# Kernel tuning notes

Measured on AMD Instinct MI355X. Metric: run time of the kernel, lower is better.

Reference implementation:

```python
import math
import jax, jax.numpy as jnp
from jax import lax
import numpy as np

D_MODEL = 1024
BATCH = 8
SEQ = 4096
DEPTH = 4

CTX_LEN = 256
GRID_W = 64
HEAD_DIM = 64
A_HEADS = 8
A_KV_HEADS = 2
A_GROUP = A_HEADS // A_KV_HEADS
A_WINDOW = 128
A_BLOCK = 128
B_HEADS = 4
NA_ROWS = 8
NA_COLS = 16
NA_QCOLS = 16
C_HEADS = 4
C_Q_RANK = 256
C_KV_RANK = 128
C_NOPE = 64
C_ROPE = 32
C_V = 64
C_BLOCK = 128
MIX_WIDTH = A_HEADS * HEAD_DIM + B_HEADS * HEAD_DIM + C_HEADS * C_V
IN_WIDTHS = (A_HEADS * HEAD_DIM, A_KV_HEADS * HEAD_DIM, A_KV_HEADS * HEAD_DIM,
             B_HEADS * HEAD_DIM, B_HEADS * HEAD_DIM, B_HEADS * HEAD_DIM,
             C_Q_RANK, C_KV_RANK, C_ROPE)
IN_WIDTH = (A_HEADS + 2 * A_KV_HEADS + 3 * B_HEADS) * HEAD_DIM + C_Q_RANK + C_KV_RANK + C_ROPE
D_FF = 4 * D_MODEL
N_MOD = 6
ROPE_BASE = 10000.0
EPS = 1e-6
NEG_INF = -1e30


def rmsnorm(x, g):
    xf = x.astype(jnp.float32)
    y = xf * lax.rsqrt(jnp.mean(jnp.square(xf), axis=-1, keepdims=True) + EPS)
    return (y * g.astype(jnp.float32)).astype(x.dtype)


def modulate(h, shift, scale):
    return h * (1 + scale) + shift


def split_cols(p):
    outs, off = [], 0
    for w in IN_WIDTHS:
        outs.append(p[..., off:off + w])
        off += w
    return outs


def split_heads(t, h):
    return t.reshape(*t.shape[:-1], h, t.shape[-1] // h)


def rope_1d(x, pos):
    half = x.shape[-1] // 2
    freqs = ROPE_BASE ** (-jnp.arange(half, dtype=jnp.float32) / half)
    ang = pos.astype(jnp.float32)[:, None] * freqs
    cos = jnp.cos(ang)[:, None, :].astype(x.dtype)
    sin = jnp.sin(ang)[:, None, :].astype(x.dtype)
    x1, x2 = x[..., :half], x[..., half:]
    return jnp.concatenate([x1 * cos - x2 * sin, x1 * sin + x2 * cos], axis=-1)


def axial_rope(x, row, col):
    n = x.shape[-1] // 2
    return jnp.concatenate([rope_1d(x[..., :n], row), rope_1d(x[..., n:], col)], axis=-1)


def joint_softmax(parts, sink=None):
    parts = [p.astype(jnp.float32) for p in parts]
    m = parts[0].max(axis=-1, keepdims=True)
    for p in parts[1:]:
        m = jnp.maximum(m, p.max(axis=-1, keepdims=True))
    if sink is not None:
        sink = sink.astype(jnp.float32)
        m = jnp.maximum(m, sink)
    exps = [jnp.exp(p - m) for p in parts]
    denom = exps[0].sum(axis=-1, keepdims=True)
    for e in exps[1:]:
        denom = denom + e.sum(axis=-1, keepdims=True)
    if sink is not None:
        denom = denom + jnp.exp(sink - m)
    return [e / denom for e in exps]


def dense_attention(q, k, v, sink=None):
    scale = q.shape[-1] ** -0.5
    s = jnp.einsum('bqhd,bkhd->bhqk', q, k) * scale
    (p,) = joint_softmax([s], None if sink is None else sink[:, None, None])
    return jnp.einsum('bhqk,bkhd->bqhd', p.astype(v.dtype), v)


def windowed_gqa(q, k, v, k_ctx, v_ctx, sink):
    B, S, _, d = q.shape
    nb = S // A_BLOCK
    qb = q.reshape(B, nb, A_BLOCK, A_KV_HEADS, A_GROUP, d)
    pad = ((0, 0), (A_BLOCK, A_BLOCK), (0, 0), (0, 0))

    def band(t):
        tb = jnp.pad(t, pad).reshape(B, nb + 2, A_BLOCK, A_KV_HEADS, d)
        return jnp.concatenate([tb[:, :-2], tb[:, 1:-1], tb[:, 2:]], axis=2)

    kb, vb = band(k), band(v)
    qi = np.arange(A_BLOCK)[:, None]
    ks = np.arange(3 * A_BLOCK)[None, :]
    rel = ks - A_BLOCK - qi
    kpos = (np.arange(nb)[:, None, None] - 1) * A_BLOCK + ks[None]
    mask = (np.abs(rel)[None] <= A_WINDOW) & (kpos >= 0) & (kpos < S)
    scale = d ** -0.5
    s_loc = jnp.einsum('bnqkgd,bnskd->bnkgqs', qb, kb) * scale
    s_loc = jnp.where(mask[None, :, None, None], s_loc.astype(jnp.float32), NEG_INF)
    s_ctx = jnp.einsum('bnqkgd,bckd->bnkgqc', qb, k_ctx) * scale
    p_loc, p_ctx = joint_softmax([s_loc, s_ctx], sink.reshape(A_KV_HEADS, A_GROUP)[:, :, None, None])
    o = (jnp.einsum('bnkgqs,bnskd->bnqkgd', p_loc.astype(v.dtype), vb)
         + jnp.einsum('bnkgqc,bckd->bnqkgd', p_ctx.astype(v.dtype), v_ctx))
    return o.reshape(B, S, A_HEADS * d)


def na_layout(rows):
    kr, kc = min(NA_ROWS, rows), NA_COLS
    qr, qc = math.gcd(rows, NA_ROWS), NA_QCOLS
    krb, kcb = min(qr - 1 + kr, rows), min(qc - 1 + kc, GRID_W)
    nrb, ncb = rows // qr, GRID_W // qc
    q_r = np.arange(nrb)[:, None] * qr + np.arange(qr)[None, :]
    q_c = np.arange(ncb)[:, None] * qc + np.arange(qc)[None, :]
    w_r = np.clip(q_r - kr // 2, 0, rows - kr)
    w_c = np.clip(q_c - kc // 2, 0, GRID_W - kc)
    k_r = np.minimum(w_r[:, 0], rows - krb)[:, None] + np.arange(krb)[None, :]
    k_c = np.minimum(w_c[:, 0], GRID_W - kcb)[:, None] + np.arange(kcb)[None, :]
    qr6 = q_r[:, None, :, None, None, None]
    qc6 = q_c[None, :, None, :, None, None]
    wr6 = w_r[:, None, :, None, None, None]
    wc6 = w_c[None, :, None, :, None, None]
    kr6 = k_r[:, None, None, None, :, None]
    kc6 = k_c[None, :, None, None, None, :]
    shape6 = (nrb, ncb, qr, qc, krb, kcb)

    def flat(a):
        return np.broadcast_to(a, shape6).reshape(nrb, ncb, qr * qc, krb * kcb)

    mask = flat((kr6 >= wr6) & (kr6 < wr6 + kr) & (kc6 >= wc6) & (kc6 < wc6 + kc))
    d_r = flat(np.clip(kr6 - qr6, 1 - NA_ROWS, NA_ROWS - 1) + NA_ROWS - 1)
    d_c = flat(np.clip(kc6 - qc6, 1 - NA_COLS, NA_COLS - 1) + NA_COLS - 1)
    key_tok = (k_r[:, None, :, None] * GRID_W + k_c[None, :, None, :]).reshape(nrb, ncb, krb * kcb)
    return qr, qc, nrb, ncb, mask, d_r, d_c, key_tok


def neighbourhood_attention(q, k, v, k_ctx, v_ctx, rpb):
    B, S, H, d = q.shape
    rows = S // GRID_W
    qr, qc, nrb, ncb, mask, d_r, d_c, key_tok = na_layout(rows)
    qb = q.reshape(B, nrb, qr, ncb, qc, H, d).transpose(0, 1, 3, 2, 4, 5, 6).reshape(B, nrb, ncb, qr * qc, H, d)
    kg = k[:, key_tok]
    vg = v[:, key_tok]
    scale = d ** -0.5
    bias = rpb[:, d_r, d_c].transpose(1, 2, 0, 3, 4)
    s_loc = jnp.einsum('bijqhd,bijkhd->bijhqk', qb, kg) * scale
    s_loc = jnp.where(mask[:, :, None], s_loc.astype(jnp.float32) + bias.astype(jnp.float32), NEG_INF)
    s_ctx = jnp.einsum('bijqhd,bchd->bijhqc', qb, k_ctx) * scale
    p_loc, p_ctx = joint_softmax([s_loc, s_ctx])
    o = (jnp.einsum('bijhqk,bijkhd->bijqhd', p_loc.astype(v.dtype), vg)
         + jnp.einsum('bijhqc,bchd->bijqhd', p_ctx.astype(v.dtype), v_ctx))
    o = o.reshape(B, nrb, ncb, qr, qc, H, d).transpose(0, 1, 3, 2, 4, 5, 6)
    return o.reshape(B, S, H * d)


def mla_q(cq, g, w_uq):
    q = split_heads(rmsnorm(cq, g) @ w_uq, C_HEADS)
    return q[..., :C_NOPE], q[..., C_NOPE:]


def mla_kv(ckv, g, w_ukv):
    kv = split_heads(rmsnorm(ckv, g) @ w_ukv, C_HEADS)
    return kv[..., :C_NOPE], kv[..., C_NOPE:]


def mla_latent(q_nope, q_rope, k_nope, k_rope, v, kn_ctx, kr_ctx, v_ctx):
    B, S, H, _ = q_nope.shape
    kn_all = jnp.concatenate([k_nope, kn_ctx], axis=1)
    kr_all = jnp.concatenate([k_rope, kr_ctx], axis=1)
    v_all = jnp.concatenate([v, v_ctx], axis=1)
    scale = (C_NOPE + C_ROPE) ** -0.5
    nb = S // C_BLOCK

    def block(args):
        qn, qp = args
        s = jnp.einsum('bqhd,bkhd->bhqk', qn, kn_all) + jnp.einsum('bqhr,bkr->bhqk', qp, kr_all)
        (p,) = joint_softmax([s * scale])
        return jnp.einsum('bhqk,bkhd->bqhd', p.astype(v_all.dtype), v_all)

    def to_blocks(t):
        return jnp.moveaxis(t.reshape(B, nb, C_BLOCK, *t.shape[2:]), 1, 0)

    o = lax.map(block, (to_blocks(q_nope), to_blocks(q_rope)))
    return jnp.moveaxis(o, 0, 1).reshape(B, S, H * C_V)


def sq_relu_mlp(h, w1, w2):
    return jnp.square(jax.nn.relu(h @ w1)) @ w2


def setup_inputs(seed: int = 0) -> dict:
    key = jax.random.key(seed)
    ks = jax.random.split(key, 19)

    def nrm(k, shape, s):
        return jax.random.normal(k, shape, jnp.float32) * s

    def gain(k, shape):
        return 1.0 + 0.1 * jax.random.normal(k, shape, jnp.float32)

    return {
        'x': nrm(ks[0], (BATCH, SEQ, D_MODEL), 1.0),
        'c': nrm(ks[1], (BATCH, D_MODEL), 1.0),
        'ctx': nrm(ks[2], (BATCH, CTX_LEN, D_MODEL), 1.0),
        'c_ctx': nrm(ks[3], (D_MODEL,), 1.0),
        'w_ada': nrm(ks[4], (DEPTH, D_MODEL, N_MOD * D_MODEL), 0.5 * D_MODEL ** -0.5),
        'b_ada': nrm(ks[5], (DEPTH, N_MOD * D_MODEL), 0.02),
        'norm1_g': gain(ks[6], (DEPTH, D_MODEL)),
        'norm2_g': gain(ks[7], (DEPTH, D_MODEL)),
        'w_in': nrm(ks[8], (DEPTH, D_MODEL, IN_WIDTH), D_MODEL ** -0.5),
        'attn_sink': nrm(ks[9], (DEPTH, A_HEADS), 0.5),
        'na_rpb': nrm(ks[10], (DEPTH, B_HEADS, 2 * NA_ROWS - 1, 2 * NA_COLS - 1), 0.2),
        'mla_q_norm_g': gain(ks[11], (DEPTH, C_Q_RANK)),
        'mla_w_uq': nrm(ks[12], (DEPTH, C_Q_RANK, C_HEADS * (C_NOPE + C_ROPE)), C_Q_RANK ** -0.5),
        'mla_kv_norm_g': gain(ks[13], (DEPTH, C_KV_RANK)),
        'mla_w_ukv': nrm(ks[14], (DEPTH, C_KV_RANK, C_HEADS * (C_NOPE + C_V)), C_KV_RANK ** -0.5),
        'w_out': nrm(ks[15], (DEPTH, MIX_WIDTH, D_MODEL), MIX_WIDTH ** -0.5),
        'w_mlp_in': nrm(ks[16], (DEPTH, D_MODEL, D_FF), D_MODEL ** -0.5),
        'w_mlp_out': nrm(ks[17], (DEPTH, D_FF, D_MODEL), D_FF ** -0.5),
        'final_norm_g': gain(ks[18], (D_MODEL,)),
    }


def reference(x, c, ctx, c_ctx, w_ada, b_ada, norm1_g, norm2_g, w_in, attn_sink, na_rpb,
              mla_q_norm_g, mla_w_uq, mla_kv_norm_g, mla_w_ukv, w_out, w_mlp_in, w_mlp_out,
              final_norm_g):
    B, S, _ = x.shape
    C = ctx.shape[1]
    tok = jnp.arange(S)
    row, col = tok // GRID_W, tok % GRID_W
    silu_c = jax.nn.silu(c)
    silu_cc = jax.nn.silu(c_ctx)
    for l in range(DEPTH):
        last = l == DEPTH - 1
        mod_x = jnp.split((silu_c @ w_ada[l] + b_ada[l])[:, None, :], N_MOD, axis=-1)
        mod_c = jnp.split(silu_cc @ w_ada[l] + b_ada[l], N_MOD, axis=-1)

        hx = modulate(rmsnorm(x, norm1_g[l]), mod_x[0], mod_x[1])
        hc = modulate(rmsnorm(ctx, norm1_g[l]), mod_c[0], mod_c[1])
        xa_q, xa_k, xa_v, xb_q, xb_k, xb_v, xc_q, xc_kv, xc_kr = split_cols(hx @ w_in[l])
        ca_q, ca_k, ca_v, cb_q, cb_k, cb_v, cc_q, cc_kv, cc_kr = split_cols(hc @ w_in[l])

# ... rest of the reference not shown
```

## Files before the change

kernel.hip:

```cpp
#include <hip/hip_runtime.h>
#include <hip/hip_cooperative_groups.h>
#include <cstdio>
#include <cstdint>
namespace cg = cooperative_groups;
namespace pg8 {
#define PG8_LAS __attribute__((address_space(3)))
typedef unsigned short bf16_t;
typedef short bf16x8 __attribute__((ext_vector_type(8)));
typedef float f32x4 __attribute__((ext_vector_type(4)));
typedef unsigned u32x4 __attribute__((ext_vector_type(4)));
constexpr int BM = 256, BK = 64, HALF = 128, HTB = HALF * BK * 2  , STAGE_BYTES = 8 * HTB, NXCD = 8, WGM = 8;

__host__ __device__ __forceinline__ int lds_byte(int r, int c) { const int st = (r >> 4) * 2 + (c >> 5), rr = r & 15, cc = c & 31, ob = rr * 64 + cc * 2; return st * 1024 + (ob ^ (((ob >> 9) & 1) << 5)); }
__host__ __device__ __forceinline__ void stage_rc(int b, int& R, int& C) { const int st = b / 1024, sb = b % 1024, swz = sb ^ (((sb >> 9) & 1) << 5); R = (st >> 1) * 16 + swz / 64; C = (st & 1) * 32 + (swz % 64) / 2; }
__host__ __device__ __forceinline__ int perm32(int rho) { const int n = rho >> 4, i = rho & 15; return 8 * (i >> 2) + 4 * n + (i & 3); }

struct Unit { int pm, pn; };
struct Gemm { const bf16_t* A; const bf16_t* Bt; int M, N, K; };

struct StaticOrder {
    int nM, nN, nwg, G, c;
    __host__ __device__ void init(int M, int N, int G_, int c_) { nM = M / BM; nN = N / BM; nwg = nM * nN; G = G_; c = c_; }
    __host__ __device__ bool next(int i, Unit& u) const {
        const long L = (long)i * G + c; if (L >= nwg) return false;
// ... 116 lines not shown
#undef PG8_SA
#undef PG8_SB
#undef PG8_STAGE
#undef PG8_LDA
#undef PG8_LDB
#undef PG8_MMA
#undef PG8_WAIT_V
#undef PG8_WAIT_L
#undef PG8_BAR
#undef PG8_SCHED
}
}

#define LAS __attribute__((address_space(3)))
#define DI __device__ __forceinline__
typedef unsigned short bf16;
typedef float f32x4 __attribute__((ext_vector_type(4)));
typedef float f32x16 __attribute__((ext_vector_type(16)));
typedef short bf16x8 __attribute__((ext_vector_type(8)));
typedef short s16x4 __attribute__((ext_vector_type(4)));
typedef unsigned u32x2 __attribute__((ext_vector_type(2)));
typedef unsigned u32x4 __attribute__((ext_vector_type(4)));
typedef float f32x2_t __attribute__((ext_vector_type(2)));
typedef __bf16 bf16x2_t __attribute__((ext_vector_type(2)));

#ifndef MK_MASK
#define MK_MASK 0x1ff
#endif
#define PH_EN(k) (((MK_MASK) >> (k)) & 1)
#ifndef MK_PER_PHASE
// ... 21 lines not shown
constexpr size_t WS_H1 = 170 * MiB;
constexpr size_t WS_PROJ = 170 * MiB;
constexpr size_t WS_CQ = 272 * MiB;
constexpr size_t WS_CKV = 289 * MiB;
constexpr size_t WS_QM = 298 * MiB;
constexpr size_t WS_KVM = 324 * MiB;
constexpr size_t WS_KRR = 358 * MiB;
constexpr size_t WS_MIX = 362 * MiB;
constexpr size_t WS_SSQX = 442 * MiB;
constexpr size_t WS_BIAS1 = 444 * MiB;
constexpr size_t WS_BIAS4 = 445 * MiB;
constexpr size_t WS_END = 446 * MiB;
constexpr int LDS_BYTES = 131072 + 256;

DI unsigned cvtpk(float lo, float hi) { f32x2_t v = {lo, hi}; bf16x2_t b = __builtin_convertvector(v, bf16x2_t); return __builtin_bit_cast(unsigned, b); }
DI void st4bf(bf16* p, f32x4 v) { u32x2 w; w.x = cvtpk(v[0], v[1]); w.y = cvtpk(v[2], v[3]); *(u32x2*)p = w; }
DI float wave_sum(float v) {
#pragma unroll
    for (int o = 1; o < 64; o <<= 1) v += __shfl_xor(v, o);
    return v;
}
DI float fexp2(float x) { return __builtin_amdgcn_exp2f(x); }
#define LDS_WAIT() asm volatile("s_waitcnt lgkmcnt(0)" ::: "memory")

DI f32x4 rope8(f32x4 v, const float* tab  , int fq) {
    const int i0 = 4 * (fq & 1);
    const f32x4 cs = *(const f32x4*)(tab + i0), sn = *(const f32x4*)(tab + 8 + i0);
    f32x4 o;
#pragma unroll
    for (int j = 0; j < 4; ++j) { const float pr = __shfl_xor(v[j], 32); o[j] = (fq < 2) ? v[j] * cs[j] - pr * sn[j] : pr * sn[j] + v[j] * cs[j]; }
    return o;
}

struct EpiInProj {
    static constexpr bool PERM = false, AFTER_DRAIN = false;
    bf16 *proj, *cqb, *ckvb, *krr; float *ssq_q, *ssq_kv; const float *tabA, *tabC; const float *ssqx, *bias;
    DI void operator()(const f32x4 (&acc0)[2][2][4][2], const pg8::Unit& u, int wr, int wc, int fr, int fq) const {
// ... 122 lines not shown
            for (int n = 0; n < 2; ++n) bv[bj][n] = *(const f32x4*)(bias + mi * 4096 + col0 + bj * 128 + 4 * n);
#pragma unroll
        for (int ai = 0; ai < 2; ++ai)
#pragma unroll
            for (int m = 0; m < 4; ++m) {
                int row = u.pm * 256 + ai * 128 + wr * 64 + m * 16 + fr;
                asm volatile("" : "+v"(row) :: "memory");
                const float rsx = rsqrtf(ssqx[row] * (1.0f / 1024.0f) + EPSN);
                bf16* rowp = H + (size_t)row * DFF + col0;
#pragma unroll
                for (int bj = 0; bj < 2; ++bj) {
                    f32x4 v0 = acc[ai][bj][m][0] * rsx + bv[bj][0], v1 = acc[ai][bj][m][1] * rsx + bv[bj][1];
#pragma unroll
                    for (int j = 0; j < 4; ++j) { const float a = fmaxf(v0[j], 0.f), b = fmaxf(v1[j], 0.f); v0[j] = a * a; v1[j] = b * b; }
                    u32x4 w; w.x = cvtpk(v0[0], v0[1]); w.y = cvtpk(v0[2], v0[3]); w.z = cvtpk(v1[0], v1[1]); w.w = cvtpk(v1[2], v1[3]);
                    *(u32x4*)(rowp + bj * 128) = w;
                }
            }
    }
};

struct EpiResid {
    static constexpr bool PERM = false, AFTER_DRAIN = false;
    const float *srcx, *srcc; float *dstx, *dstc; const float* gate; bf16* xg; float* ssq_out; const float *gn, *scn; int donorm;
    DI void operator()(const f32x4 (&acc)[2][2][4][2], const pg8::Unit& u, int wr, int wc, int fr, int fq) const {
        const bool isx = u.pm < 128; const int mi = isx ? (u.pm >> 4) : 8;
        const int col0 = u.pn * 256 + wc * 32 + 4 * fq;
        f32x4 gv[2][2], gp[2][2];
#pragma unroll
        for (int bj = 0; bj < 2; ++bj)
#pragma unroll
            for (int n = 0; n < 2; ++n) { const int c = col0 + bj * 128 + n * 16; gv[bj][n] = *(const f32x4*)(gate + mi * 6144 + c);
                gp[bj][n] = donorm ? *(const f32x4*)(gn + c) * (*(const f32x4*)(scn + mi * 6144 + c) + 1.0f) : (f32x4){0.f, 0.f, 0.f, 0.f}; }
#pragma unroll
        for (int ai = 0; ai < 2; ++ai)
#pragma unroll
            for (int m = 0; m < 4; ++m) {
                int row = u.pm * 256 + ai * 128 + wr * 64 + m * 16 + fr;
                asm volatile("" : "+v"(row) :: "memory");
                const float* s = isx ? srcx + (size_t)row * DM : srcc + (size_t)(row - MX) * DM;
                float* d = isx ? dstx + (size_t)row * DM : dstc + (size_t)(row - MX) * DM;
                float ss = 0.f;
#pragma unroll
                for (int bj = 0; bj < 2; ++bj)
#pragma unroll
                    for (int n = 0; n < 2; ++n) { const int off = col0 + bj * 128 + n * 16;
                        const f32x4 xn = *(const f32x4*)(s + off) + gv[bj][n] * acc[ai][bj][m][n];
                        *(f32x4*)(d + off) = xn;
                        if (donorm) { ss += (xn[0] * xn[0] + xn[1] * xn[1]) + (xn[2] * xn[2] + xn[3] * xn[3]); st4bf(xg + (size_t)row * DM + off, xn * gp[bj][n]); } }
                if (donorm) { ss += __shfl_xor(ss, 16); ss += __shfl_xor(ss, 32); if (fq == 0) atomicAdd(ssq_out + row, ss); }
            }
    }
};

DI void transpose_item(const float* W, int K, int N, bf16* WT, const float* kscale, LAS float* scr, int item, int lane) {
    const int nblk = N / 32, kb = item / nblk, nb = item % nblk, k0 = 64 * kb, n0 = 32 * nb;
#pragma unroll 8
    for (int i = 0; i < 32; ++i) { const int kk = 2 * i + (lane >> 5); float w = W[(size_t)(k0 + kk) * N + n0 + (lane & 31)]; if (kscale) w *= kscale[k0 + kk]; scr[kk * 33 + (lane & 31)] = w; }
    LDS_WAIT();
    const int c = lane & 7;
#pragma unroll
    for (int j = 0; j < 4; ++j) { const int n = (lane >> 3) + 8 * j; const LAS float* s = scr + (8 * c) * 33 + n;
        u32x4 o; o.x = cvtpk(s[0 * 33], s[1 * 33]); o.y = cvtpk(s[2 * 33], s[3 * 33]); o.z = cvtpk(s[4 * 33], s[5 * 33]); o.w = cvtpk(s[6 * 33], s[7 * 33]);
        *(u32x4*)(WT + (size_t)(n0 + n) * K + k0 + 8 * c) = o; }
    LDS_WAIT();
}

DI void gemv9_item(const float* W, int ldw, int nvalid, int n0, const LAS float* sl, LAS float* red, const float* addb, float* out, int ldo, const int tid) {
    const int col = tid & 63, kg = tid >> 6, n = n0 + col;
    float acc[9];
#pragma unroll
    for (int mi = 0; mi < 9; ++mi) acc[mi] = 0.f;
    if (n < nvalid) {
        const float* w = W + (size_t)(kg * 128) * ldw + n;
#pragma unroll 4
        for (int k = 0; k < 128; ++k) { const float wv = w[(size_t)k * ldw];
#pragma unroll
            for (int mi = 0; mi < 9; ++mi) acc[mi] += sl[mi * 1024 + kg * 128 + k] * wv; }
    }
#pragma unroll
    for (int mi = 0; mi < 9; ++mi) red[(kg * 9 + mi) * 64 + col] = acc[mi];
    __syncthreads();
    for (int o = tid; o < 576; o += NTHR) { const int mi = o >> 6, cq = o & 63; float sacc = (addb && n0 + cq < nvalid) ? addb[n0 + cq] : 0.f;
#pragma unroll
        for (int g = 0; g < 8; ++g) sacc += red[(g * 9 + mi) * 64 + cq];
        out[(size_t)mi * ldo + n0 + cq] = sacc; }
    __syncthreads();
}

struct Args { const float* in[19]; float* out; unsigned char* ws; int ph_lo, ph_hi; };

DI void prologue(const Args& a, LAS unsigned char* lds, const int tid) {
    const int lane = tid & 63, wave = __builtin_amdgcn_readfirstlane(tid >> 6);
    const int G = gridDim.x, bx = blockIdx.x;
    unsigned char* ws = a.ws;
    {
        LAS float* sl = (LAS float*)lds;
        LAS float* red = (LAS float*)(lds + 36864);
        const float* c = a.in[1]; const float* cc = a.in[3]; const float* w_ada = a.in[4]; const float* b_ada = a.in[5];
        float* mods = (float*)(ws + WS_MODS);
        for (int idx = tid; idx < 9 * 1024; idx += NTHR) { const int mi = idx >> 10, k = idx & 1023; const float v = mi < 8 ? c[mi * 1024 + k] : cc[k]; sl[idx] = v / (1.0f + expf(-v)); }
        __syncthreads();
        for (int item = bx; item < DEPTH * 96; item += G) {
            const int l = item / 96, n0 = (item % 96) * 64;
            gemv9_item(w_ada + (size_t)l * 1024 * 6144, 6144, 6144, n0, sl, red, b_ada + l * 6144, mods + (size_t)l * 9 * 6144, 6144, tid);
        }
    }
    {
        const int gid = bx * NTHR + tid, NG = G * NTHR;
// ... 16 lines not shown
        constexpr int I_IN = 16 * 61, I_OUT = 16 * 32, I_W1 = 16 * 128, I_W2 = 64 * 32, I_UQ = 4 * 12, I_UKV = 2 * 16, I_L = I_IN + I_OUT + I_W1 + I_W2 + I_UQ + I_UKV;
        for (int it = gw; it < DEPTH * I_L; it += NGW) {
            const int l = it / I_L; int r = it % I_L; unsigned char* wb = ws + WS_W + l * WL_STRIDE;
            if (r < I_IN) { transpose_item(a.in[8] + (size_t)l * 1024 * INW, 1024, INW, (bf16*)(wb + WL_IN), nullptr, scr, r, lane); continue; } r -= I_IN;
            if (r < I_OUT) { transpose_item(a.in[15] + (size_t)l * 1024 * 1024, 1024, 1024, (bf16*)(wb + WL_OUT), nullptr, scr, r, lane); continue; } r -= I_OUT;
            if (r < I_W1) { transpose_item(a.in[16] + (size_t)l * 1024 * 4096, 1024, 4096, (bf16*)(wb + WL_W1), nullptr, scr, r, lane); continue; } r -= I_W1;
            if (r < I_W2) { transpose_item(a.in[17] + (size_t)l * 4096 * 1024, 4096, 1024, (bf16*)(wb + WL_W2), nullptr, scr, r, lane); continue; } r -= I_W2;
            if (r < I_UQ) { transpose_item(a.in[12] + (size_t)l * 256 * 384, 256, 384, (bf16*)(wb + WL_UQ), a.in[11] + l * 256, scr, r, lane); continue; } r -= I_UQ;
            transpose_item(a.in[14] + (size_t)l * 128 * 512, 128, 512, (bf16*)(wb + WL_UKV), a.in[13] + l * 128, scr, r, lane);
        }
    }
}

DI void phase1(const Args& a, LAS unsigned char* lds, const int tid) {
    unsigned char* ws = a.ws;
    const int G = gridDim.x, bx = blockIdx.x;
    const float* mods = (const float*)(ws + WS_MODS);
    {
        LAS float* sl = (LAS float*)lds; LAS float* red = (LAS float*)(lds + 36864);
        float* bias1 = (float*)(ws + WS_BIAS1); float* bias4 = (float*)(ws + WS_BIAS4);
        for (int item = bx; item < DEPTH * 96; item += G) {
            const int l = item / 96, r = item % 96, which = r < 32 ? 0 : 1, tile = which ? r - 32 : r;
            const float* mv = mods + (size_t)l * 9 * 6144 + (which ? 3 : 0) * 1024;
            for (int idx = tid; idx < 9 * 1024; idx += NTHR) sl[idx] = mv[(size_t)(idx >> 10) * 6144 + (idx & 1023)];
            __syncthreads();
            if (!which) gemv9_item(a.in[8] + (size_t)l * 1024 * INW, INW, INW, tile * 64, sl, red, nullptr, bias1 + (size_t)l * 9 * 2048, 2048, tid);
            else gemv9_item(a.in[16] + (size_t)l * 1024 * DFF, DFF, DFF, tile * 64, sl, red, nullptr, bias4 + (size_t)l * 9 * 4096, 4096, tid);
        }
    }
    {
        const int lane = tid & 63, gw = bx * 8 + (tid >> 6), NGW = G * 8;
// ... 17 lines not shown
}
DI void final_norm_phase(float* x, const float* g, const int tid) {
    const int lane = tid & 63, gw = blockIdx.x * 8 + (tid >> 6), NGW = gridDim.x * 8;
    for (int row = gw; row < MX; row += NGW) {
        f32x4* xr = (f32x4*)(x + (size_t)row * DM) + lane;
        f32x4 v[4]; float s = 0.f;
#pragma unroll
        for (int j = 0; j < 4; ++j) { v[j] = xr[64 * j]; s += (v[j][0] * v[j][0] + v[j][1] * v[j][1]) + (v[j][2] * v[j][2] + v[j][3] * v[j][3]); }
        const float r = rsqrtf(wave_sum(s) * (1.0f / DM) + EPSN);
#pragma unroll
        for (int j = 0; j < 4; ++j) { const f32x4 gg = *(const f32x4*)(g + 256 * j + 4 * lane); xr[64 * j] = v[j] * r * gg; }
    }
}

struct AttnP { const bf16 *proj, *qm, *kvm, *krr; bf16* mix; const float* sink; const float* rpb; };
constexpr int A_VS = 144, L_K = 0, L_V = 64 * 208, L_B = L_V + 64 * A_VS;

template <int TYPE> DI int key_row(int t, int j, int b, int nblk, int kr0, int kc0) {
    if (t < 4) return MX + b * 256 + t * 64 + j;
    const int tt = t - 4;
    if (TYPE == 0) return b * 4096 + (nblk - 1) * 128 + tt * 64 + j;
    if (TYPE == 1) { const int tr = tt / 3, tc = tt - 3 * tr; return b * 4096 + (kr0 + 4 * tr + (j >> 4)) * 64 + kc0 + 16 * tc + (j & 15); }
    return b * 4096 + tt * 64 + j;
}

template <int TYPE> DI void attn_unit(const AttnP& P, int uid, bool isctx, LAS unsigned char* lds, const int tid) {
    constexpr int DQK = TYPE == 2 ? 96 : 64, NKS = DQK / 16, KSTR = DQK * 2 + 16;
    const int lane = tid & 63, w = __builtin_amdgcn_readfirstlane(tid >> 6), r = lane & 31, h = lane >> 5;
    int b, hd, kvh = 0, qrow, nblk = 0, kr0 = 0, kc0 = 0, qr = 0, qc = 0, tb0 = 4, tb1 = 4;
    if (TYPE == 0) {
        int gp;
        if (!isctx) { b = uid >> 7; kvh = (uid >> 6) & 1; nblk = (uid >> 1) & 31; gp = uid & 1; qrow = b * 4096 + nblk * 128 + (w & 3) * 32 + r; tb0 = nblk == 0 ? 6 : 4; tb1 = nblk == 31 ? 8 : 10; }
        else { b = uid >> 3; kvh = (uid >> 2) & 1; gp = (uid >> 1) & 1; nblk = uid & 1; qrow = MX + b * 256 + nblk * 128 + (w & 3) * 32 + r; }
        hd = kvh * 4 + gp * 2 + (w >> 2);
    } else if (TYPE == 1) {
        if (!isctx) { b = uid >> 6; hd = (uid >> 4) & 3; const int ib = (uid >> 1) & 7, cp = uid & 1;
            qr = 8 * ib + 2 * (w & 3) + (r >> 4); qc = 16 * (2 * cp + (w >> 2)) + (r & 15); qrow = b * 4096 + qr * 64 + qc;
            kr0 = min(max(8 * ib - 4, 0), 48); kc0 = 16 * cp; tb1 = 16; }
        else { b = uid >> 2; hd = uid & 3; qrow = MX + b * 256 + w * 32 + r; }
    } else {
        if (!isctx) { b = uid >> 6; hd = (uid >> 4) & 3; qrow = b * 4096 + (uid & 15) * 256 + w * 32 + r; tb1 = 68; }
        else { b = uid >> 2; hd = uid & 3; qrow = MX + b * 256 + w * 32 + r; }
    }
    const int NTA = 4 + (tb1 - tb0);
    const bf16* qp; int ocol;
    if (TYPE == 0) { qp = P.proj + (size_t)qrow * PJS + hd * 64; ocol = hd * 64; }
    else if (TYPE == 1) { qp = P.proj + (size_t)qrow * PJS + 768 + hd * 64; ocol = 512 + hd * 64; }
    else { qp = P.qm + (size_t)qrow * 384 + hd * 96; ocol = 768 + hd * 64; }
    bf16x8 qf[NKS];
#pragma unroll
    for (int ks = 0; ks < NKS; ++ks) qf[ks] = *(const bf16x8*)(qp + 16 * ks + 8 * h);

    __syncthreads();
    LAS float* lbias = (LAS float*)(lds + L_B);
    if (TYPE == 1 && !isctx) { if (tid < 465) lbias[tid] = P.rpb[hd * 465 + tid] * LOG2E; }

    float m_ = -1e30f, l_ = 0.f;
    if (TYPE == 0) { m_ = P.sink[hd] * LOG2E; l_ = (h == 0) ? 1.f : 0.f; }
    f32x16 o0, o1;
#pragma unroll
    for (int i = 0; i < 16; ++i) { o0[i] = 0.f; o1[i] = 0.f; }

    u32x4 kreg, vreg, rreg = {0u, 0u, 0u, 0u};
    const int sj = tid >> 3, sc = tid & 7;
#define AT_LOAD(t) do { const int kr_ = key_row<TYPE>((t), sj, b, nblk, kr0, kc0); \
        if (TYPE == 2) { const bf16* base_ = P.kvm + (size_t)kr_ * 512 + hd * 128 + sc * 8; kreg = *(const u32x4*)base_; vreg = *(const u32x4*)(base_ + 64); \
            if (tid < 256) { const int kr2_ = key_row<TYPE>((t), tid >> 2, b, nblk, kr0, kc0); rreg = *(const u32x4*)(P.krr + (size_t)kr2_ * 32 + (tid & 3) * 8); } } \
        else { const bf16* base_ = P.proj + (size_t)kr_ * PJS + (TYPE == 0 ? 512 + kvh * 64 : 1024 + hd * 64) + sc * 8; kreg = *(const u32x4*)base_; vreg = *(const u32x4*)(base_ + (TYPE == 0 ? 128 : 256)); } } while (0)
    AT_LOAD(0);
    const int q4 = (lane & 15) >> 2, p4 = lane & 3, blk = (lane >> 4) & 1;
    const LAS unsigned char* vb = lds + L_V + (4 * h + q4) * A_VS + (16 * blk + 4 * p4) * 2;
    const LAS unsigned char* kb0 = lds + L_K + r * KSTR + 16 * h;
    const int wr_ = min(max(qr - 4, 0), 56), wc_ = min(max(qc - 8, 0), 48);
    const int qi = (w & 3) * 32 + r;

    for (int it = 0; it < NTA; ++it) {
        const int t = it < 4 ? it : it - 4 + tb0;
        __syncthreads();
        *(LAS u32x4*)(lds + L_K + sj * KSTR + sc * 16) = kreg;
        *(LAS u32x4*)(lds + L_V + sj * A_VS + sc * 16) = vreg;
        if (TYPE == 2) { if (tid < 256) *(LAS u32x4*)(lds + L_K + (tid >> 2) * KSTR + 128 + (tid & 3) * 16) = rreg; }
        __syncthreads();
        if (it + 1 < NTA) { const int tn = (it + 1) < 4 ? (it + 1) : (it + 1) - 4 + tb0; AT_LOAD(tn); }
        f32x16 p0, p1;
#pragma unroll
        for (int i = 0; i < 16; ++i) { p0[i] = 0.f; p1[i] = 0.f; }
#pragma unroll
        for (int ks = 0; ks < NKS; ++ks) {
            const bf16x8 a0 = *(const LAS bf16x8*)(kb0 + ks * 32), a1 = *(const LAS bf16x8*)(kb0 + 32 * KSTR + ks * 32);
            p0 = __builtin_amdgcn_mfma_f32_32x32x16_bf16(a0, qf[ks], p0, 0, 0, 0);
            p1 = __builtin_amdgcn_mfma_f32_32x32x16_bf16(a1, qf[ks], p1, 0, 0, 0);
        }
        if (t >= 4) {
            if (TYPE == 0) {
                const int d0 = 64 * (t - 4) - qi + 4 * h;
#pragma unroll
                for (int i = 0; i < 16; ++i) { const int e = d0 + (i & 3) + 8 * (i >> 2);
                    if ((unsigned)e > 256u) p0[i] = -1e30f;
                    if ((unsigned)(e + 32) > 256u) p1[i] = -1e30f; }
            } else if (TYPE == 1) {
                const int tt = t - 4, tr = tt / 3, tc = tt - 3 * tr;
                const int krb = kr0 + 4 * tr, kcb = kc0 + 16 * tc + 4 * h;
#pragma unroll
                for (int i = 0; i < 16; ++i) {
                    const int kc = kcb + (i & 3) + 8 * ((i >> 2) & 1);
                    const bool cv = (unsigned)(kc - wc_) < 16u;
                    const int ci = kc - qc + 15;
                    { const int kr = krb + (i >> 3); const bool v = cv && ((unsigned)(kr - wr_) < 8u); const int idx = v ? (kr - qr + 7) * 31 + ci : 0; const float bv = lbias[idx]; p0[i] = v ? p0[i] + bv : -1e30f; }
                    { const int kr = krb + 2 + (i >> 3); const bool v = cv && ((unsigned)(kr - wr_) < 8u); const int idx = v ? (kr - qr + 7) * 31 + ci : 0; const float bv = lbias[idx]; p1[i] = v ? p1[i] + bv : -1e30f; }
                }
            }
        }
        float mx = fmaxf(p0[0], p1[0]);
#pragma unroll
        for (int i = 1; i < 16; ++i) mx = fmaxf(mx, fmaxf(p0[i], p1[i]));
        mx = fmaxf(mx, __shfl_xor(mx, 32));
        const float mnew = fmaxf(m_, mx), alpha = fexp2(m_ - mnew);
        m_ = mnew;
        float ls = 0.f;
#pragma unroll
        for (int i = 0; i < 16; ++i) { p0[i] = fexp2(p0[i] - mnew); p1[i] = fexp2(p1[i] - mnew); ls += p0[i] + p1[i]; }
        l_ = l_ * alpha + ls;
#pragma unroll
        for (int i = 0; i < 16; ++i) { o0[i] *= alpha; o1[i] *= alpha; }
        bf16x8 pf[4];
#pragma unroll
        for (int s = 0; s < 4; ++s) {
            u32x4 pw;
            if (s < 2) { pw.x = cvtpk(p0[8 * s + 0], p0[8 * s + 1]); pw.y = cvtpk(p0[8 * s + 2], p0[8 * s + 3]); pw.z = cvtpk(p0[8 * s + 4], p0[8 * s + 5]); pw.w = cvtpk(p0[8 * s + 6], p0[8 * s + 7]); }
            else { const int s2 = s - 2; pw.x = cvtpk(p1[8 * s2 + 0], p1[8 * s2 + 1]); pw.y = cvtpk(p1[8 * s2 + 2], p1[8 * s2 + 3]); pw.z = cvtpk(p1[8 * s2 + 4], p1[8 * s2 + 5]); pw.w = cvtpk(p1[8 * s2 + 6], p1[8 * s2 + 7]); }
            pf[s] = __builtin_bit_cast(bf16x8, pw);
        }
#pragma unroll
        for (int s = 0; s < 4; ++s) {
#pragma unroll
            for (int c = 0; c < 2; ++c) {
                const s16x4 lo = __builtin_bit_cast(s16x4, __builtin_amdgcn_ds_read_tr16_b64_v4i16((LAS s16x4*)(vb + (16 * s) * A_VS + c * 64)));
                const s16x4 hi = __builtin_bit_cast(s16x4, __builtin_amdgcn_ds_read_tr16_b64_v4i16((LAS s16x4*)(vb + (16 * s + 8) * A_VS + c * 64)));
                const bf16x8 vf = __builtin_shufflevector(lo, hi, 0, 1, 2, 3, 4, 5, 6, 7);
                if (c == 0) o0 = __builtin_amdgcn_mfma_f32_32x32x16_bf16(vf, pf[s], o0, 0, 0, 0);
                else o1 = __builtin_amdgcn_mfma_f32_32x32x16_bf16(vf, pf[s], o1, 0, 0, 0);
            }
        }
    }
#undef AT_LOAD
    const float lt = l_ + __shfl_xor(l_, 32), inv = 1.0f / lt;
    bf16* op = P.mix + (size_t)qrow * DM + ocol + 4 * h;
#pragma unroll
    for (int g = 0; g < 4; ++g) {
        const f32x4 v0 = {o0[4 * g] * inv, o0[4 * g + 1] * inv, o0[4 * g + 2] * inv, o0[4 * g + 3] * inv};
        const f32x4 v1 = {o1[4 * g] * inv, o1[4 * g + 1] * inv, o1[4 * g + 2] * inv, o1[4 * g + 3] * inv};
        st4bf(op + 8 * g, v0); st4bf(op + 32 + 8 * g, v1);
    }
}

DI void attn_phase(const AttnP& P, bool last, LAS unsigned char* lds, const int tid) {
    const int G = gridDim.x, bx = blockIdx.x;
    const int vcu = (G % 8 == 0) ? (bx % 8) * (G / 8) + bx / 8 : bx;
    const int NU = 2048 + (last ? 0 : 128);
    for (int u = vcu; u < NU; u += G) {
        if (u < 512) attn_unit<2>(P, u, false, lds, tid);
        else if (u < 1024) attn_unit<1>(P, u - 512, false, lds, tid);
        else if (u < 2048) attn_unit<0>(P, u - 1024, false, lds, tid);
        else if (u < 2080) attn_unit<2>(P, u - 2048, true, lds, tid);
        else if (u < 2112) attn_unit<1>(P, u - 2080, true, lds, tid);
        else attn_unit<0>(P, u - 2112, true, lds, tid);
    }
}

#define XB_TMO      128
#define XB_XCNT(j)  (256  + 64 * (j))
#define XB_XSUB(j)  (1280 + 64 * (j))
#define XB_XGEN(j)  (2304 + 64 * (j))
#define XB_TOP      3328
#define XB_TOPGEN   3392
// ... 154 lines not shown
```

Measured before the change: 6.312 ms.

## Software-pipeline attention units with double-buffered K/V and lazy softmax rescaling

Restructures the attention inner loop so K and V tiles live in double-buffered LDS. Two wave groups run staggered schedules: one group computes QK^T while the other does softmax and PV, which overlaps MFMA work with VALU exp and mask work. It also adds lazy online-softmax rescaling that only rescales when the running max grows past a threshold, plus v_max3 reductions and explicit global address-space casts. Smaller edits raise unroll factors and pin scalar values. The cost is more LDS use and more code complexity, and lazy rescaling carries a risk of precision or overflow differences.

```diff
diff --git a/kernel.hip b/kernel.hip
--- a/kernel.hip
+++ b/kernel.hip
@@ -154,6 +154,7 @@
 
 #define LAS __attribute__((address_space(3)))
 #define DI __device__ __forceinline__
+#define GAS __attribute__((address_space(1)))
 typedef unsigned short bf16;
 typedef float f32x4 __attribute__((ext_vector_type(4)));
 typedef float f32x16 __attribute__((ext_vector_type(16)));
@@ -205,13 +206,14 @@
 constexpr int LDS_BYTES = 131072 + 256;
 
 DI unsigned cvtpk(float lo, float hi) { f32x2_t v = {lo, hi}; bf16x2_t b = __builtin_convertvector(v, bf16x2_t); return __builtin_bit_cast(unsigned, b); }
-DI void st4bf(bf16* p, f32x4 v) { u32x2 w; w.x = cvtpk(v[0], v[1]); w.y = cvtpk(v[2], v[3]); *(u32x2*)p = w; }
+DI void st4bf(bf16* p, f32x4 v) { u32x2 w; w.x = cvtpk(v[0], v[1]); w.y = cvtpk(v[2], v[3]); *(GAS u32x2*)p = w; }
 DI float wave_sum(float v) {
 #pragma unroll
     for (int o = 1; o < 64; o <<= 1) v += __shfl_xor(v, o);
     return v;
 }
 DI float fexp2(float x) { return __builtin_amdgcn_exp2f(x); }
+DI float max3f(float a, float b, float c) { float r; asm("v_max3_f32 %0, %1, %2, %3" : "=v"(r) : "v"(a), "v"(b), "v"(c)); return r; }
 #define LDS_WAIT() asm volatile("s_waitcnt lgkmcnt(0)" ::: "memory")
 
 DI f32x4 rope8(f32x4 v, const float* tab  , int fq) {
@@ -364,7 +366,7 @@
 #pragma unroll
                     for (int j = 0; j < 4; ++j) { const float a = fmaxf(v0[j], 0.f), b = fmaxf(v1[j], 0.f); v0[j] = a * a; v1[j] = b * b; }
                     u32x4 w; w.x = cvtpk(v0[0], v0[1]); w.y = cvtpk(v0[2], v0[3]); w.z = cvtpk(v1[0], v1[1]); w.w = cvtpk(v1[2], v1[3]);
-                    *(u32x4*)(rowp + bj * 128) = w;
+                    *(GAS u32x4*)(rowp + bj * 128) = w;
                 }
             }
     }
@@ -395,8 +397,8 @@
                 for (int bj = 0; bj < 2; ++bj)
 #pragma unroll
                     for (int n = 0; n < 2; ++n) { const int off = col0 + bj * 128 + n * 16;
-                        const f32x4 xn = *(const f32x4*)(s + off) + gv[bj][n] * acc[ai][bj][m][n];
-                        *(f32x4*)(d + off) = xn;
+                        const f32x4 xn = *(const GAS f32x4*)(s + off) + gv[bj][n] * acc[ai][bj][m][n];
+                        *(GAS f32x4*)(d + off) = xn;
                         if (donorm) { ss += (xn[0] * xn[0] + xn[1] * xn[1]) + (xn[2] * xn[2] + xn[3] * xn[3]); st4bf(xg + (size_t)row * DM + off, xn * gp[bj][n]); } }
                 if (donorm) { ss += __shfl_xor(ss, 16); ss += __shfl_xor(ss, 32); if (fq == 0) atomicAdd(ssq_out + row, ss); }
             }
@@ -405,7 +407,7 @@
 
 DI void transpose_item(const float* W, int K, int N, bf16* WT, const float* kscale, LAS float* scr, int item, int lane) {
     const int nblk = N / 32, kb = item / nblk, nb = item % nblk, k0 = 64 * kb, n0 = 32 * nb;
-#pragma unroll 8
+#pragma unroll 16
     for (int i = 0; i < 32; ++i) { const int kk = 2 * i + (lane >> 5); float w = W[(size_t)(k0 + kk) * N + n0 + (lane & 31)]; if (kscale) w *= kscale[k0 + kk]; scr[kk * 33 + (lane & 31)] = w; }
     LDS_WAIT();
     const int c = lane & 7;
@@ -423,7 +425,7 @@
     for (int mi = 0; mi < 9; ++mi) acc[mi] = 0.f;
     if (n < nvalid) {
         const float* w = W + (size_t)(kg * 128) * ldw + n;
-#pragma unroll 4
+#pragma unroll 16
         for (int k = 0; k < 128; ++k) { const float wv = w[(size_t)k * ldw];
 #pragma unroll
             for (int mi = 0; mi < 9; ++mi) acc[mi] += sl[mi * 1024 + kg * 128 + k] * wv; }
@@ -442,7 +444,8 @@
 
 DI void prologue(const Args& a, LAS unsigned char* lds, const int tid) {
     const int lane = tid & 63, wave = __builtin_amdgcn_readfirstlane(tid >> 6);
-    const int G = gridDim.x, bx = blockIdx.x;
+    int G = gridDim.x; asm volatile("" : "+s"(G));
+    const int bx = blockIdx.x;
     unsigned char* ws = a.ws;
     {
         LAS float* sl = (LAS float*)lds;
@@ -489,7 +492,8 @@
 
 DI void phase1(const Args& a, LAS unsigned char* lds, const int tid) {
     unsigned char* ws = a.ws;
-    const int G = gridDim.x, bx = blockIdx.x;
+    int G = gridDim.x; asm volatile("" : "+s"(G));
+    const int bx = blockIdx.x;
     const float* mods = (const float*)(ws + WS_MODS);
     {
         LAS float* sl = (LAS float*)lds; LAS float* red = (LAS float*)(lds + 36864);
@@ -537,7 +541,7 @@
 }
 
 struct AttnP { const bf16 *proj, *qm, *kvm, *krr; bf16* mix; const float* sink; const float* rpb; };
-constexpr int A_VS = 144, L_K = 0, L_V = 64 * 208, L_B = L_V + 64 * A_VS;
+constexpr int A_VS = 144, A_KB = 64 * 208, A_VB = 64 * A_VS, L_K = 0, L_V = 2 * A_KB, L_B = L_V + 2 * A_VB;
 
 template <int TYPE> DI int key_row(int t, int j, int b, int nblk, int kr0, int kc0) {
     if (t < 4) return MX + b * 256 + t * 64 + j;
@@ -545,6 +549,87 @@
     if (TYPE == 0) return b * 4096 + (nblk - 1) * 128 + tt * 64 + j;
     if (TYPE == 1) { const int tr = tt / 3, tc = tt - 3 * tr; return b * 4096 + (kr0 + 4 * tr + (j >> 4)) * 64 + kc0 + 16 * tc + (j & 15); }
     return b * 4096 + tt * 64 + j;
+}
+
+constexpr float ATHR = 6.0f;
+template <int TYPE> struct AttnCtx { int t_qi, t_h, kr0, kc0, qr, qc, wr_, wc_; };
+
+template <int TYPE, int NKS, int KSTR> DI void at_mfma_block(f32x16& p0, f32x16& p1, f32x16& o0, f32x16& o1, const bf16x8 (&qf)[NKS], const bf16x8 (&pf)[4], float m_,
+                                                             const LAS unsigned char* kb0, const LAS unsigned char* vb, bool do_s, bool do_pv) {
+    if (do_s) {
+        const float nm = -m_;
+#pragma unroll
+        for (int i = 0; i < 16; ++i) { p0[i] = nm; p1[i] = nm; }
+#pragma unroll
+        for (int ks = 0; ks < NKS; ++ks) {
+            const bf16x8 a0 = *(const LAS bf16x8*)(kb0 + ks * 32), a1 = *(const LAS bf16x8*)(kb0 + 32 * KSTR + ks * 32);
+            p0 = __builtin_amdgcn_mfma_f32_32x32x16_bf16(a0, qf[ks], p0, 0, 0, 0);
+            p1 = __builtin_amdgcn_mfma_f32_32x32x16_bf16(a1, qf[ks], p1, 0, 0, 0);
+            if (ks & 1) asm volatile("" ::: "memory");
+        }
+    }
+    if (do_pv) {
+#pragma unroll
+        for (int s = 0; s < 4; ++s) {
+#pragma unroll
+            for (int c = 0; c < 2; ++c) {
+                const s16x4 lo = __builtin_bit_cast(s16x4, __builtin_amdgcn_ds_read_tr16_b64_v4i16((LAS s16x4*)(vb + (16 * s) * A_VS + c * 64)));
+                const s16x4 hi = __builtin_bit_cast(s16x4, __builtin_amdgcn_ds_read_tr16_b64_v4i16((LAS s16x4*)(vb + (16 * s + 8) * A_VS + c * 64)));
+                const bf16x8 vf = __builtin_shufflevector(lo, hi, 0, 1, 2, 3, 4, 5, 6, 7);
+                if (c == 0) o0 = __builtin_amdgcn_mfma_f32_32x32x16_bf16(vf, pf[s], o0, 0, 0, 0);
+                else o1 = __builtin_amdgcn_mfma_f32_32x32x16_bf16(vf, pf[s], o1, 0, 0, 0);
+            }
+            asm volatile("" ::: "memory");
+        }
+    }
+}
+
+template <int TYPE> DI void at_valu_block(f32x16& p0, f32x16& p1, f32x16& o0, f32x16& o1, bf16x8 (&pf)[4], float& m_, float& l_, int t, bool first,
+                                          int qi, int h, int kr0, int kc0, int qr, int qc, int wr_, int wc_, const LAS float* lbias) {
+    if (t >= 4) {
+        if (TYPE == 0) {
+            const int d0 = 64 * (t - 4) - qi + 4 * h;
+#pragma unroll
+            for (int i = 0; i < 16; ++i) { const int e = d0 + (i & 3) + 8 * (i >> 2);
+                if ((unsigned)e > 256u) p0[i] = -1e30f;
+                if ((unsigned)(e + 32) > 256u) p1[i] = -1e30f; }
+        } else if (TYPE == 1) {
+            const int tt = t - 4, tr = tt / 3, tc = tt - 3 * tr;
+            const int krb = kr0 + 4 * tr, kcb = kc0 + 16 * tc + 4 * h;
+#pragma unroll
+            for (int i = 0; i < 16; ++i) {
+                const int kc = kcb + (i & 3) + 8 * ((i >> 2) & 1);
+                const bool cv = (unsigned)(kc - wc_) < 16u;
+                const int ci = kc - qc + 15;
+                { const int kr = krb + (i >> 3); const bool v = cv && ((unsigned)(kr - wr_) < 8u); const int idx = v ? (kr - qr + 7) * 31 + ci : 0; const float bv = lbias[idx]; p0[i] = v ? p0[i] + bv : -1e30f; }
+                { const int kr = krb + 2 + (i >> 3); const bool v = cv && ((unsigned)(kr - wr_) < 8u); const int idx = v ? (kr - qr + 7) * 31 + ci : 0; const float bv = lbias[idx]; p1[i] = v ? p1[i] + bv : -1e30f; }
+            }
+        }
+    }
+    asm volatile("s_nop 15\n\ts_nop 7" : "+v"(p0), "+v"(p1));
+    float mxa = max3f(p0[0], p0[1], p1[0]), mxb = max3f(p0[2], p0[3], p1[1]); mxa = max3f(mxa, p1[2], p1[3]);
+#pragma unroll
+    for (int i = 4; i < 16; i += 4) { mxa = max3f(mxa, p0[i], p0[i + 1]); mxb = max3f(mxb, p0[i + 2], p0[i + 3]); mxa = max3f(mxa, p1[i], p1[i + 1]); mxb = max3f(mxb, p1[i + 2], p1[i + 3]); }
+    float mx = max3f(mxa, mxb, mxb);
+    mx = max3f(mx, __shfl_xor(mx, 32), mx);
+    if (first || __any(mx > ATHR)) {
+        const float dl = (TYPE != 0 && first) ? mx : fmaxf(mx, 0.f);
+        const float alpha = fexp2(-dl);
+        m_ += dl; l_ *= alpha;
+#pragma unroll
+        for (int i = 0; i < 16; ++i) { p0[i] -= dl; p1[i] -= dl; o0[i] *= alpha; o1[i] *= alpha; }
+    }
+    float ls = 0.f;
+#pragma unroll
+    for (int i = 0; i < 16; ++i) { p0[i] = fexp2(p0[i]); p1[i] = fexp2(p1[i]); ls += p0[i] + p1[i]; }
+    l_ += ls;
+#pragma unroll
+    for (int s = 0; s < 4; ++s) {
+        u32x4 pw;
+        if (s < 2) { pw.x = cvtpk(p0[8 * s + 0], p0[8 * s + 1]); pw.y = cvtpk(p0[8 * s + 2], p0[8 * s + 3]); pw.z = cvtpk(p0[8 * s + 4], p0[8 * s + 5]); pw.w = cvtpk(p0[8 * s + 6], p0[8 * s + 7]); }
+        else { const int s2 = s - 2; pw.x = cvtpk(p1[8 * s2 + 0], p1[8 * s2 + 1]); pw.y = cvtpk(p1[8 * s2 + 2], p1[8 * s2 + 3]); pw.z = cvtpk(p1[8 * s2 + 4], p1[8 * s2 + 5]); pw.w = cvtpk(p1[8 * s2 + 6], p1[8 * s2 + 7]); }
+        pf[s] = __builtin_bit_cast(bf16x8, pw);
+    }
 }
 
 template <int TYPE> DI void attn_unit(const AttnP& P, int uid, bool isctx, LAS unsigned char* lds, const int tid) {
@@ -572,101 +657,76 @@
     else { qp = P.qm + (size_t)qrow * 384 + hd * 96; ocol = 768 + hd * 64; }
     bf16x8 qf[NKS];
 #pragma unroll
-    for (int ks = 0; ks < NKS; ++ks) qf[ks] = *(const bf16x8*)(qp + 16 * ks + 8 * h);
-
+    for (int ks = 0; ks < NKS; ++ks) qf[ks] = *(const GAS bf16x8*)(qp + 16 * ks + 8 * h);
+
+    float m_ = 0.f, l_ = 0.f;
+    if (TYPE == 0) { m_ = P.sink[hd] * LOG2E; l_ = (h == 0) ? 1.f : 0.f; }
+    f32x16 o0, o1, p0, p1;
+#pragma unroll
+    for (int i = 0; i < 16; ++i) { o0[i] = 0.f; o1[i] = 0.f; p0[i] = 0.f; p1[i] = 0.f; }
+    bf16x8 pf[4];
+#pragma unroll
+    for (int s = 0; s < 4; ++s) pf[s] = (bf16x8){0, 0, 0, 0, 0, 0, 0, 0};
+
+    u32x4 kreg, vreg, rreg = {0u, 0u, 0u, 0u};
+    const int sj = tid >> 3, sc = tid & 7;
+#define AT_TILE(it_) ((it_) < 4 ? (it_) : (it_) - 4 + tb0)
+#define AT_LOADK(t) do { const int kr_ = key_row<TYPE>((t), sj, b, nblk, kr0, kc0); \
+        if (TYPE == 2) { kreg = *(const GAS u32x4*)(P.kvm + (size_t)kr_ * 512 + hd * 128 + sc * 8); \
+            if (tid < 256) { const int kr2_ = key_row<TYPE>((t), tid >> 2, b, nblk, kr0, kc0); rreg = *(const GAS u32x4*)(P.krr + (size_t)kr2_ * 32 + (tid & 3) * 8); } } \
+        else kreg = *(const GAS u32x4*)(P.proj + (size_t)kr_ * PJS + (TYPE == 0 ? 512 + kvh * 64 : 1024 + hd * 64) + sc * 8); } while (0)
+#define AT_LOADV(t) do { const int kr_ = key_row<TYPE>((t), sj, b, nblk, kr0, kc0); \
+        if (TYPE == 2) vreg = *(const GAS u32x4*)(P.kvm + (size_t)kr_ * 512 + hd * 128 + 64 + sc * 8); \
+        else vreg = *(const GAS u32x4*)(P.proj + (size_t)kr_ * PJS + (TYPE == 0 ? 640 + kvh * 64 : 1280 + hd * 64) + sc * 8); } while (0)
+#define AT_STOREK(bi) do { *(LAS u32x4*)(lds + L_K + (bi) * A_KB + sj * KSTR + sc * 16) = kreg; \
+        if (TYPE == 2) { if (tid < 256) *(LAS u32x4*)(lds + L_K + (bi) * A_KB + (tid >> 2) * KSTR + 128 + (tid & 3) * 16) = rreg; } } while (0)
+#define AT_STOREV(bi) do { *(LAS u32x4*)(lds + L_V + (bi) * A_VB + sj * A_VS + sc * 16) = vreg; } while (0)
+    AT_LOADK(0);
     __syncthreads();
     LAS float* lbias = (LAS float*)(lds + L_B);
-    if (TYPE == 1 && !isctx) { if (tid < 465) lbias[tid] = P.rpb[hd * 465 + tid] * LOG2E; }
-
-    float m_ = -1e30f, l_ = 0.f;
-    if (TYPE == 0) { m_ = P.sink[hd] * LOG2E; l_ = (h == 0) ? 1.f : 0.f; }
-    f32x16 o0, o1;
-#pragma unroll
-    for (int i = 0; i < 16; ++i) { o0[i] = 0.f; o1[i] = 0.f; }
-
-    u32x4 kreg, vreg, rreg = {0u, 0u, 0u, 0u};
-    const int sj = tid >> 3, sc = tid & 7;
-#define AT_LOAD(t) do { const int kr_ = key_row<TYPE>((t), sj, b, nblk, kr0, kc0); \
-        if (TYPE == 2) { const bf16* base_ = P.kvm + (size_t)kr_ * 512 + hd * 128 + sc * 8; kreg = *(const u32x4*)base_; vreg = *(const u32x4*)(base_ + 64); \
-            if (tid < 256) { const int kr2_ = key_row<TYPE>((t), tid >> 2, b, nblk, kr0, kc0); rreg = *(const u32x4*)(P.krr + (size_t)kr2_ * 32 + (tid & 3) * 8); } } \
-        else { const bf16* base_ = P.proj + (size_t)kr_ * PJS + (TYPE == 0 ? 512 + kvh * 64 : 1024 + hd * 64) + sc * 8; kreg = *(const u32x4*)base_; vreg = *(const u32x4*)(base_ + (TYPE == 0 ? 128 : 256)); } } while (0)
-    AT_LOAD(0);
+    if (TYPE == 1 && !isctx) { if (tid < 465) lbias[tid] = ((const GAS float*)P.rpb)[hd * 465 + tid] * LOG2E; }
+    AT_STOREK(0);
+    AT_LOADK(AT_TILE(1)); AT_LOADV(0);
+    __syncthreads();
     const int q4 = (lane & 15) >> 2, p4 = lane & 3, blk = (lane >> 4) & 1;
-    const LAS unsigned char* vb = lds + L_V + (4 * h + q4) * A_VS + (16 * blk + 4 * p4) * 2;
-    const LAS unsigned char* kb0 = lds + L_K + r * KSTR + 16 * h;
+    const int voff = L_V + (4 * h + q4) * A_VS + (16 * blk + 4 * p4) * 2;
+    const int koff = L_K + r * KSTR + 16 * h;
     const int wr_ = min(max(qr - 4, 0), 56), wc_ = min(max(qc - 8, 0), 48);
     const int qi = (w & 3) * 32 + r;
-
-    for (int it = 0; it < NTA; ++it) {
-        const int t = it < 4 ? it : it - 4 + tb0;
-        __syncthreads();
-        *(LAS u32x4*)(lds + L_K + sj * KSTR + sc * 16) = kreg;
-        *(LAS u32x4*)(lds + L_V + sj * A_VS + sc * 16) = vreg;
-        if (TYPE == 2) { if (tid < 256) *(LAS u32x4*)(lds + L_K + (tid >> 2) * KSTR + 128 + (tid & 3) * 16) = rreg; }
-        __syncthreads();
-        if (it + 1 < NTA) { const int tn = (it + 1) < 4 ? (it + 1) : (it + 1) - 4 + tb0; AT_LOAD(tn); }
-        f32x16 p0, p1;
-#pragma unroll
-        for (int i = 0; i < 16; ++i) { p0[i] = 0.f; p1[i] = 0.f; }
-#pragma unroll
-        for (int ks = 0; ks < NKS; ++ks) {
-            const bf16x8 a0 = *(const LAS bf16x8*)(kb0 + ks * 32), a1 = *(const LAS bf16x8*)(kb0 + 32 * KSTR + ks * 32);
-            p0 = __builtin_amdgcn_mfma_f32_32x32x16_bf16(a0, qf[ks], p0, 0, 0, 0);
-            p1 = __builtin_amdgcn_mfma_f32_32x32x16_bf16(a1, qf[ks], p1, 0, 0, 0);
-        }
-        if (t >= 4) {
-            if (TYPE == 0) {
-                const int d0 = 64 * (t - 4) - qi + 4 * h;
-#pragma unroll
-                for (int i = 0; i < 16; ++i) { const int e = d0 + (i & 3) + 8 * (i >> 2);
-                    if ((unsigned)e > 256u) p0[i] = -1e30f;
-                    if ((unsigned)(e + 32) > 256u) p1[i] = -1e30f; }
-            } else if (TYPE == 1) {
-                const int tt = t - 4, tr = tt / 3, tc = tt - 3 * tr;
-                const int krb = kr0 + 4 * tr, kcb = kc0 + 16 * tc + 4 * h;
-#pragma unroll
-                for (int i = 0; i < 16; ++i) {
-                    const int kc = kcb + (i & 3) + 8 * ((i >> 2) & 1);
-                    const bool cv = (unsigned)(kc - wc_) < 16u;
-                    const int ci = kc - qc + 15;
-                    { const int kr = krb + (i >> 3); const bool v = cv && ((unsigned)(kr - wr_) < 8u); const int idx = v ? (kr - qr + 7) * 31 + ci : 0; const float bv = lbias[idx]; p0[i] = v ? p0[i] + bv : -1e30f; }
-                    { const int kr = krb + 2 + (i >> 3); const bool v = cv && ((unsigned)(kr - wr_) < 8u); const int idx = v ? (kr - qr + 7) * 31 + ci : 0; const float bv = lbias[idx]; p1[i] = v ? p1[i] + bv : -1e30f; }
-                }
-            }
-        }
-        float mx = fmaxf(p0[0], p1[0]);
-#pragma unroll
-        for (int i = 1; i < 16; ++i) mx = fmaxf(mx, fmaxf(p0[i], p1[i]));
-        mx = fmaxf(mx, __shfl_xor(mx, 32));
-        const float mnew = fmaxf(m_, mx), alpha = fexp2(m_ - mnew);
-        m_ = mnew;
-        float ls = 0.f;
-#pragma unroll
-        for (int i = 0; i < 16; ++i) { p0[i] = fexp2(p0[i] - mnew); p1[i] = fexp2(p1[i] - mnew); ls += p0[i] + p1[i]; }
-        l_ = l_ * alpha + ls;
-#pragma unroll
-        for (int i = 0; i < 16; ++i) { o0[i] *= alpha; o1[i] *= alpha; }
-        bf16x8 pf[4];
-#pragma unroll
-        for (int s = 0; s < 4; ++s) {
-            u32x4 pw;
-            if (s < 2) { pw.x = cvtpk(p0[8 * s + 0], p0[8 * s + 1]); pw.y = cvtpk(p0[8 * s + 2], p0[8 * s + 3]); pw.z = cvtpk(p0[8 * s + 4], p0[8 * s + 5]); pw.w = cvtpk(p0[8 * s + 6], p0[8 * s + 7]); }
-            else { const int s2 = s - 2; pw.x = cvtpk(p1[8 * s2 + 0], p1[8 * s2 + 1]); pw.y = cvtpk(p1[8 * s2 + 2], p1[8 * s2 + 3]); pw.z = cvtpk(p1[8 * s2 + 4], p1[8 * s2 + 5]); pw.w = cvtpk(p1[8 * s2 + 6], p1[8 * s2 + 7]); }
-            pf[s] = __builtin_bit_cast(bf16x8, pw);
-        }
-#pragma unroll
-        for (int s = 0; s < 4; ++s) {
-#pragma unroll
-            for (int c = 0; c < 2; ++c) {
-                const s16x4 lo = __builtin_bit_cast(s16x4, __builtin_amdgcn_ds_read_tr16_b64_v4i16((LAS s16x4*)(vb + (16 * s) * A_VS + c * 64)));
-                const s16x4 hi = __builtin_bit_cast(s16x4, __builtin_amdgcn_ds_read_tr16_b64_v4i16((LAS s16x4*)(vb + (16 * s + 8) * A_VS + c * 64)));
-                const bf16x8 vf = __builtin_shufflevector(lo, hi, 0, 1, 2, 3, 4, 5, 6, 7);
-                if (c == 0) o0 = __builtin_amdgcn_mfma_f32_32x32x16_bf16(vf, pf[s], o0, 0, 0, 0);
-                else o1 = __builtin_amdgcn_mfma_f32_32x32x16_bf16(vf, pf[s], o1, 0, 0, 0);
-            }
-        }
-    }
-#undef AT_LOAD
+    const bool grp1 = (w >> 2) != 0;
+
+#define AT_STAGE(it) do { if ((it) + 1 < NTA) AT_STOREK(((it) + 1) & 1); AT_STOREV((it) & 1); \
+        if ((it) + 2 < NTA) AT_LOADK(AT_TILE((it) + 2)); if ((it) + 1 < NTA) AT_LOADV(AT_TILE((it) + 1)); __syncthreads(); } while (0)
+    if (!grp1) {
+        for (int it = 0; it < NTA; ++it) {
+            const int t = AT_TILE(it);
+            const LAS unsigned char* kb0 = lds + (it & 1) * A_KB + koff;
+            const LAS unsigned char* vb = lds + ((it + 1) & 1) * A_VB + voff;
+            at_mfma_block<TYPE, NKS, KSTR>(p0, p1, o0, o1, qf, pf, m_, kb0, vb, true, it > 0);
+            at_valu_block<TYPE>(p0, p1, o0, o1, pf, m_, l_, t, it == 0, qi, h, kr0, kc0, qr, qc, wr_, wc_, lbias);
+            AT_STAGE(it);
+        }
+        const LAS unsigned char* vb = lds + ((NTA - 1) & 1) * A_VB + voff;
+        at_mfma_block<TYPE, NKS, KSTR>(p0, p1, o0, o1, qf, pf, m_, vb, vb, false, true);
+    } else {
+        for (int it = 0; it < NTA; ++it) {
+            const int tp = AT_TILE(it - 1);
+            const LAS unsigned char* kb0 = lds + (it & 1) * A_KB + koff;
+            const LAS unsigned char* vb = lds + ((it + 1) & 1) * A_VB + voff;
+            if (it > 0) at_valu_block<TYPE>(p0, p1, o0, o1, pf, m_, l_, tp, it == 1, qi, h, kr0, kc0, qr, qc, wr_, wc_, lbias);
+            at_mfma_block<TYPE, NKS, KSTR>(p0, p1, o0, o1, qf, pf, m_, kb0, vb, true, it > 0);
+            AT_STAGE(it);
+        }
+        const LAS unsigned char* vb = lds + ((NTA - 1) & 1) * A_VB + voff;
+        at_valu_block<TYPE>(p0, p1, o0, o1, pf, m_, l_, AT_TILE(NTA - 1), false, qi, h, kr0, kc0, qr, qc, wr_, wc_, lbias);
+        at_mfma_block<TYPE, NKS, KSTR>(p0, p1, o0, o1, qf, pf, m_, vb, vb, false, true);
+    }
+#undef AT_STAGE
+#undef AT_LOADK
+#undef AT_LOADV
+#undef AT_STOREK
+#undef AT_STOREV
+#undef AT_TILE
     const float lt = l_ + __shfl_xor(l_, 32), inv = 1.0f / lt;
     bf16* op = P.mix + (size_t)qrow * DM + ocol + 4 * h;
 #pragma unroll
@@ -677,11 +737,12 @@
     }
 }
 
-DI void attn_phase(const AttnP& P, bool last, LAS unsigned char* lds, const int tid) {
+DI void attn_phase(const AttnP& P, bool last, LAS unsigned char* lds, const int tid_in) {
     const int G = gridDim.x, bx = blockIdx.x;
     const int vcu = (G % 8 == 0) ? (bx % 8) * (G / 8) + bx / 8 : bx;
     const int NU = 2048 + (last ? 0 : 128);
     for (int u = vcu; u < NU; u += G) {
+        int tid = tid_in; asm volatile("" : "+v"(tid));
         if (u < 512) attn_unit<2>(P, u, false, lds, tid);
         else if (u < 1024) attn_unit<1>(P, u - 512, false, lds, tid);
         else if (u < 2048) attn_unit<0>(P, u - 1024, false, lds, tid);
```

After: 6.265 ms. About the same (-0.7%).
